# Kernel tuning notes

Measured on AMD Instinct MI355X. Metric: run time of the kernel, lower is better.

The kernel has to match this reference:

```python
import jax, jax.numpy as jnp
from jax import lax

D_MODEL = 1024
BATCH = 8
SEQ = 2048
DEPTH = 4
DEC_BATCH = 128
DEC_SEQ = 1
PAST_LEN = 16384

N_MIXERS = 3
EPS = 1e-6
POOL_WINDOWS = (2, 4, 8, 16)
POOL_GROUPS = len(POOL_WINDOWS)
D_POOL = 2 * D_MODEL
POOL_GW = D_POOL // POOL_GROUPS
POOL_HIST = max(POOL_WINDOWS) - 1
SGU_CHUNK = 128
D_SG = 2 * D_MODEL
SGU_GROUPS = 4
SGU_GW = D_SG // SGU_GROUPS
DN_DK = 128
DN_DV = 128
DN_HEADS = D_MODEL // DN_DK
DN_QK = DN_HEADS * DN_DK
DN_V = DN_HEADS * DN_DV
DN_CONV_CH = 2 * DN_QK + DN_V
DN_CONV = 4
DN_CHUNK = 64
DN_PROJ = DN_CONV_CH + DN_V + 2 * DN_HEADS


F32 = jnp.float32


def rmsnorm(x, gain):
    xf = x.astype(F32)
    y = xf * lax.rsqrt(jnp.mean(xf * xf, axis=-1, keepdims=True) + EPS)
    return (y * gain.astype(F32)).astype(x.dtype)


def l2norm(x):
    xf = x.astype(F32)
    return xf * lax.rsqrt(jnp.sum(xf * xf, axis=-1, keepdims=True) + EPS)


def pool_mixer(h, hist, start_pos, w_in, w_grp, scale, w_out):
    b, t, _ = h.shape
    xb, z = jnp.split(h @ w_in, 2, axis=-1)
    x_ext = jnp.concatenate([hist.astype(xb.dtype), xb], axis=1)
    cs = jnp.cumsum(jnp.pad(x_ext.astype(F32), ((0, 0), (1, 0), (0, 0))), axis=1)
    pos = start_pos + jnp.arange(t)
    means = []
    for gi, w in enumerate(POOL_WINDOWS):
        c0, c1 = gi * POOL_GW, (gi + 1) * POOL_GW
        win = cs[:, POOL_HIST + 1:POOL_HIST + 1 + t, c0:c1] - cs[:, POOL_HIST + 1 - w:POOL_HIST + 1 - w + t, c0:c1]
        cnt = jnp.minimum(pos + 1, w).astype(F32)
        means.append(win / cnt[None, :, None])
    pooled = jnp.concatenate(means, axis=-1) - xb.astype(F32)
    mixed = jnp.einsum('btgc,gcd->btgd', pooled.reshape(b, t, POOL_GROUPS, POOL_GW), w_grp.astype(F32))
    mixed = mixed.reshape(b, t, D_POOL) * scale.astype(F32) * jax.nn.silu(z.astype(F32))
    y = mixed.astype(h.dtype) @ w_out
    return y, x_ext[:, -POOL_HIST:]


def sgu_mixer(h, w_in, ln_g, ln_b, w_s, b_s, w_out):
    b, t, _ = h.shape
    u, v, z = jnp.split(h @ w_in, 3, axis=-1)
    u = jax.nn.gelu(u.astype(F32), approximate=False)
    v = jax.nn.gelu(v.astype(F32), approximate=False)
    mu = jnp.mean(v, axis=-1, keepdims=True)
    var = jnp.mean(jnp.square(v - mu), axis=-1, keepdims=True)
    v = (v - mu) * lax.rsqrt(var + EPS) * ln_g.astype(F32) + ln_b.astype(F32)
    n = -(-t // SGU_CHUNK)
    vp = jnp.pad(v, ((0, 0), (0, n * SGU_CHUNK - t), (0, 0))).reshape(b, n, SGU_CHUNK, SGU_GROUPS, SGU_GW)
    causal = jnp.tril(jnp.ones((SGU_CHUNK, SGU_CHUNK), dtype=bool))
    ws = jnp.where(causal, w_s.astype(F32), 0.0)
    s = jnp.einsum('gij,bnjgc->bnigc', ws, vp) + b_s.astype(F32).T[None, None, :, :, None]
    s = s.reshape(b, n * SGU_CHUNK, D_SG)[:, :t]
    y = (u * s * jax.nn.silu(z.astype(F32))).astype(h.dtype) @ w_out
    return y, v.astype(h.dtype)


def gated_delta_chunked(q, k, v, g, beta, s0):
    b, t = q.shape[:2]
    n = -(-t // DN_CHUNK)
    pad = n * DN_CHUNK - t

    def to_chunks(a):
        a = jnp.pad(a, ((0, 0), (0, pad)) + ((0, 0),) * (a.ndim - 2))
        a = a.reshape((b, n, DN_CHUNK) + a.shape[2:])
        return jnp.moveaxis(jnp.moveaxis(a, 3, 2), 1, 0)

    qc, kc, vc, gc, bc = [to_chunks(a) for a in (q, k, v, g, beta)]
    gam = jnp.cumsum(gc, axis=-1)
    idx = jnp.arange(DN_CHUNK)
    incl = idx[:, None] >= idx[None, :]
    strict = idx[:, None] > idx[None, :]
    dec = jnp.exp(jnp.where(incl, gam[..., :, None] - gam[..., None, :], -jnp.inf))
    m = jnp.where(strict, bc[..., :, None] * jnp.einsum('nbhid,nbhjd->nbhij', kc, kc) * dec, 0.0)
    rhs = jnp.concatenate([bc[..., None] * vc, (bc * jnp.exp(gam))[..., None] * kc], axis=-1)
    sol = lax.linalg.triangular_solve(m + jnp.eye(DN_CHUNK, dtype=m.dtype), rhs,
                                      left_side=True, lower=True, unit_diagonal=True)
    u_val, w_k = sol[..., :DN_DV], sol[..., DN_DV:]
    qk = jnp.einsum('nbhid,nbhjd->nbhij', qc, kc) * dec
    q_dec = qc * jnp.exp(gam)[..., None]
    k_tail = kc * jnp.exp(gam[..., -1:] - gam)[..., None]
    a_last = jnp.exp(gam[..., -1])

    def step(s, xs):
        u_c, wk_c, qk_c, qd_c, kt_c, al_c = xs
        w = u_c - jnp.einsum('bhck,bhkv->bhcv', wk_c, s)
        o = jnp.einsum('bhck,bhkv->bhcv', qd_c, s) + jnp.einsum('bhij,bhjv->bhiv', qk_c, w)
        s = al_c[..., None, None] * s + jnp.einsum('bhck,bhcv->bhkv', kt_c, w)
        return s, o

    s_fin, o = lax.scan(step, s0.astype(F32), (u_val, w_k, qk, q_dec, k_tail, a_last))
    o = jnp.moveaxis(jnp.moveaxis(o, 0, 1), 2, 3)
    o = o.reshape(b, n * DN_CHUNK, DN_HEADS, DN_DV)[:, :t]
    return o, s_fin


def delta_mixer(h, conv_hist, s0, w_in, conv_w, a_log, dt_bias, o_gain, w_out):
    b, t, _ = h.shape
    proj = h @ w_in
    qkv = proj[..., :DN_CONV_CH]
    z = proj[..., DN_CONV_CH:DN_CONV_CH + DN_V]
    a = proj[..., DN_CONV_CH + DN_V:DN_CONV_CH + DN_V + DN_HEADS]
    bb = proj[..., DN_CONV_CH + DN_V + DN_HEADS:]
    x_ext = jnp.concatenate([conv_hist.astype(qkv.dtype), qkv], axis=1)
    cw = conv_w.astype(F32)
    conv = sum(x_ext[:, j:j + t].astype(F32) * cw[j] for j in range(DN_CONV))
    conv = jax.nn.silu(conv)
    q = l2norm(conv[..., :DN_QK].reshape(b, t, DN_HEADS, DN_DK)) * (DN_DK ** -0.5)
    k = l2norm(conv[..., DN_QK:2 * DN_QK].reshape(b, t, DN_HEADS, DN_DK))
    v = conv[..., 2 * DN_QK:].reshape(b, t, DN_HEADS, DN_DV)
    g = -jnp.exp(a_log.astype(F32)) * jax.nn.softplus(a.astype(F32) + dt_bias.astype(F32))
    beta = jax.nn.sigmoid(bb.astype(F32))
    o, s_new = gated_delta_chunked(q, k, v, g, beta, s0)
    o = rmsnorm(o, o_gain).reshape(b, t, DN_V) * jax.nn.silu(z.astype(F32))
    y = o.astype(h.dtype) @ w_out
    return y, x_ext[:, -(DN_CONV - 1):], s_new


def setup_inputs(seed: int = 0) -> dict:
    key = jax.random.key(seed)
    ks = iter(jax.random.split(key, 64))

    def nrm(shape, scale):
        return jax.random.normal(next(ks), shape, F32) * scale

    def gain(n):
        return 1.0 + nrm((n,), 0.02)

    def pool_params():
        return (nrm((D_MODEL, 2 * D_POOL), D_MODEL ** -0.5),
                nrm((POOL_GROUPS, POOL_GW, POOL_GW), POOL_GW ** -0.5),
                gain(D_POOL),
                nrm((D_POOL, D_MODEL), D_POOL ** -0.5))

    inp = {}
    inp["x_prompt"] = nrm((BATCH, SEQ, D_MODEL), 1.0)
    inp["x_sample"] = nrm((DEC_BATCH, DEC_SEQ, D_MODEL), 1.0)
    inp["state_pool_l0"] = nrm((DEC_BATCH, POOL_HIST, D_POOL), 1.0)
    inp["state_conv_l2"] = nrm((DEC_BATCH, DN_CONV - 1, DN_CONV_CH), 1.0)
    inp["state_delta_l2"] = nrm((DEC_BATCH, DN_HEADS, DN_DK, DN_DV), 0.3)
    inp["state_pool_l3"] = nrm((DEC_BATCH, POOL_HIST, D_POOL), 1.0)

    inp["l0_norm"] = gain(D_MODEL)
    p = pool_params()
    inp["l0_pool_w_in"], inp["l0_pool_w_grp"], inp["l0_pool_scale"], inp["l0_pool_w_out"] = p

    inp["l1_norm"] = gain(D_MODEL)
    inp["l1_sgu_w_in"] = nrm((D_MODEL, 3 * D_SG), D_MODEL ** -0.5)
    inp["l1_sgu_ln_g"] = gain(D_SG)
    inp["l1_sgu_ln_b"] = nrm((D_SG,), 0.02)
    inp["l1_sgu_w_s"] = nrm((SGU_GROUPS, SGU_CHUNK, SGU_CHUNK), SGU_CHUNK ** -0.5)
    inp["l1_sgu_b_s"] = nrm((SGU_GROUPS, SGU_CHUNK), 0.1)
    inp["l1_sgu_w_out"] = nrm((D_SG, D_MODEL), D_SG ** -0.5)

    inp["l2_norm"] = gain(D_MODEL)
    inp["l2_dn_w_in"] = nrm((D_MODEL, DN_PROJ), D_MODEL ** -0.5)
    inp["l2_dn_conv_w"] = nrm((DN_CONV, DN_CONV_CH), DN_CONV ** -0.5)
    inp["l2_dn_a_log"] = jnp.log(jax.random.uniform(next(ks), (DN_HEADS,), F32, 1.0, 16.0))
    dt = jnp.exp(jax.random.uniform(next(ks), (DN_HEADS,), F32) * (jnp.log(0.1) - jnp.log(0.001)) + jnp.log(0.001))
    inp["l2_dn_dt_bias"] = dt + jnp.log(-jnp.expm1(-dt))
    inp["l2_dn_o_gain"] = gain(DN_DV)
    inp["l2_dn_w_out"] = nrm((DN_V, D_MODEL), DN_V ** -0.5)

    inp["l3_norm"] = gain(D_MODEL)
    p = pool_params()
    inp["l3_pool_w_in"], inp["l3_pool_w_grp"], inp["l3_pool_scale"], inp["l3_pool_w_out"] = p

    inp["final_norm"] = gain(D_MODEL)
    return inp


def reference(x_prompt, x_sample, state_pool_l0, state_conv_l2, state_delta_l2, state_pool_l3,
              l0_norm, l0_pool_w_in, l0_pool_w_grp, l0_pool_scale, l0_pool_w_out,
              l1_norm, l1_sgu_w_in, l1_sgu_ln_g, l1_sgu_ln_b, l1_sgu_w_s, l1_sgu_b_s, l1_sgu_w_out,
              l2_norm, l2_dn_w_in, l2_dn_conv_w, l2_dn_a_log, l2_dn_dt_bias, l2_dn_o_gain, l2_dn_w_out,
              l3_norm, l3_pool_w_in, l3_pool_w_grp, l3_pool_scale, l3_pool_w_out,
              final_norm):
    norms = (l0_norm, l1_norm, l2_norm, l3_norm)
    layer_params = (
        (l0_pool_w_in, l0_pool_w_grp, l0_pool_scale, l0_pool_w_out),
        (l1_sgu_w_in, l1_sgu_ln_g, l1_sgu_ln_b, l1_sgu_w_s, l1_sgu_b_s, l1_sgu_w_out),
        (l2_dn_w_in, l2_dn_conv_w, l2_dn_a_log, l2_dn_dt_bias, l2_dn_o_gain, l2_dn_w_out),
        (l3_pool_w_in, l3_pool_w_grp, l3_pool_scale, l3_pool_w_out),
    )
    sample_states = ((state_pool_l0,), (), (state_conv_l2, state_delta_l2), (state_pool_l3,))
    bp = x_prompt.shape[0]
    xp, xs = x_prompt, x_sample
    new_states = []
    for i in range(DEPTH):
        hp = rmsnorm(xp, norms[i])
        hs = rmsnorm(xs, norms[i])
        prm = layer_params[i]
        kind = i % N_MIXERS
        if kind == 0:
            hist0 = jnp.zeros((bp, POOL_HIST, D_POOL), xp.dtype)
            yp, pool_p = pool_mixer(hp, hist0, 0, *prm)
            ys, pool_s = pool_mixer(hs, sample_states[i][0], PAST_LEN, *prm)
            new_states.append((pool_p, pool_s))
        elif kind == 1:
            yp, _ = sgu_mixer(hp, *prm)
            ys, v_s = sgu_mixer(hs, *prm)
            new_states.append((v_s,))
        else:
            conv0 = jnp.zeros((bp, DN_CONV - 1, DN_CONV_CH), xp.dtype)
            s0 = jnp.zeros((bp, DN_HEADS, DN_DK, DN_DV), F32)
            yp, conv_p, dn_p = delta_mixer(hp, conv0, s0, *prm)
            ys, conv_s, dn_s = delta_mixer(hs, sample_states[i][0], sample_states[i][1], *prm)
            new_states.append((conv_p, conv_s, dn_p, dn_s))
        xp = xp + yp
        xs = xs + ys
    y_prompt = rmsnorm(xp, final_norm)
    y_sample = rmsnorm(xs, final_norm)
    (pool0_p, pool0_s), (sgu1_s,), (conv2_p, conv2_s, dn2_p, dn2_s), (pool3_p, pool3_s) = new_states
    return (y_prompt, y_sample, pool0_p, pool0_s, sgu1_s, conv2_p, conv2_s, dn2_p, dn2_s, pool3_p, pool3_s)
```

## Files before the change

### kernel.hip

```cpp
#include <hip/hip_runtime.h>
#include <hip/hip_cooperative_groups.h>
#include <cstdio>
namespace cg = cooperative_groups;

#ifndef PH_MASK
#define PH_MASK 0x7fff
#endif
#ifndef MULTI_LAUNCH
#define MULTI_LAUNCH 0
#endif

typedef unsigned short u16;
using bf16x8 = __attribute__((ext_vector_type(8))) short;
using f32x4 = __attribute__((ext_vector_type(4))) float;
#define DI __device__ __forceinline__

constexpr int T = 16512;
constexpr int TP = 16384;
constexpr float EPS = 1e-6f;
constexpr int NPHASE = 15;
constexpr int LDS_BYTES = 73728;

constexpr size_t O_Y = 0;
constexpr size_t O_POOL0P = (size_t)T * 1024;
constexpr size_t O_POOL0S = O_POOL0P + 8 * 15 * 2048;
constexpr size_t O_SGUV = O_POOL0S + 128 * 15 * 2048;
constexpr size_t O_CONVP = O_SGUV + 128 * 2048;
constexpr size_t O_CONVS = O_CONVP + 8 * 3 * 3072;
constexpr size_t O_DNP = O_CONVS + 128 * 3 * 3072;
constexpr size_t O_DNS = O_DNP + 8 * 8 * 128 * 128;
constexpr size_t O_POOL3P = O_DNS + (size_t)128 * 8 * 128 * 128;
constexpr size_t O_POOL3S = O_POOL3P + 8 * 15 * 2048;

constexpr size_t W_0IN = 0;
constexpr size_t W_0GRP = W_0IN + (size_t)4096 * 1024 * 2;
constexpr size_t W_0OUT = W_0GRP + (size_t)4 * 512 * 512 * 2;
constexpr size_t W_1IN = W_0OUT + (size_t)1024 * 2048 * 2;
constexpr size_t W_1WS = W_1IN + (size_t)6144 * 1024 * 2;
constexpr size_t W_1OUT = W_1WS + (size_t)4 * 128 * 128 * 2;
constexpr size_t W_2IN = W_1OUT + (size_t)1024 * 2048 * 2;
constexpr size_t W_2OUT = W_2IN + (size_t)4224 * 1024 * 2;
constexpr size_t W_3IN = W_2OUT + (size_t)1024 * 1024 * 2;
constexpr size_t W_3GRP = W_3IN + (size_t)4096 * 1024 * 2;
constexpr size_t W_3OUT = W_3GRP + (size_t)4 * 512 * 512 * 2;
constexpr size_t W_A = W_3OUT + (size_t)1024 * 2048 * 2;
constexpr size_t ABC = (size_t)T * 2048 * 2;
constexpr size_t W_B = W_A + ABC;
constexpr size_t W_C = W_B + ABC;
constexpr size_t W_STAT = W_C + ABC;
constexpr size_t W_G = W_STAT + (size_t)15 * T * 4;
constexpr size_t W_BETA = W_G + (size_t)T * 8 * 4;
constexpr size_t W_ALAST = W_BETA + (size_t)T * 8 * 4;
constexpr size_t W_WSS = W_ALAST + 2048 * 4;
constexpr size_t W_KSS = W_WSS + 128 * 8 * 128 * 4;
constexpr size_t W_EGS = W_KSS + 128 * 8 * 128 * 4;
constexpr size_t W_END = W_EGS + 128 * 8 * 4;
constexpr size_t A_HALO = 0;
constexpr size_t A_KTT = A_HALO + (size_t)256 * 3 * 3072 * 2;
constexpr size_t A_QK = A_KTT + (size_t)2048 * 8192 * 2;

struct Params {
  const float* in[31];
  float* out;
  char* ws;
};

DI int TID() { int t = threadIdx.x; asm volatile("" : "+v"(t)); return t; }
DI float bf2f(u16 x) { return __uint_as_float(((unsigned)x) << 16); }
typedef __bf16 bf16v2_t __attribute__((ext_vector_type(2)));
typedef float f32v2_t __attribute__((ext_vector_type(2)));
DI unsigned pack2(float a, float b) {
  f32v2_t f = {a, b};
  bf16v2_t h = __builtin_convertvector(f, bf16v2_t);
  return __builtin_bit_cast(unsigned, h);
}
DI u16 f2bf(float x) { return (u16)(pack2(x, 0.f) & 0xffffu); }
DI void unpack8(const uint4& u, float* f) {
  f[0] = __uint_as_float(u.x << 16); f[1] = __uint_as_float(u.x & 0xffff0000u);
  f[2] = __uint_as_float(u.y << 16); f[3] = __uint_as_float(u.y & 0xffff0000u);
  f[4] = __uint_as_float(u.z << 16); f[5] = __uint_as_float(u.z & 0xffff0000u);
  f[6] = __uint_as_float(u.w << 16); f[7] = __uint_as_float(u.w & 0xffff0000u);
}
DI uint4 pack8(const float* f) {
  uint4 u;
  u.x = pack2(f[0], f[1]); u.y = pack2(f[2], f[3]); u.z = pack2(f[4], f[5]); u.w = pack2(f[6], f[7]);
  return u;
}
DI float silu_f(float x) { return x / (1.f + __expf(-x)); }
DI float gelu_f(float x) { return 0.5f * x * (1.f + erff(x * 0.70710678118654752f)); }
DI float wave_sum(float v) {
#pragma unroll
  for (int o = 32; o > 0; o >>= 1) v += __shfl_xor(v, o, 64);
  return v;
}
DI float sum8(float v) {
  v += __shfl_xor(v, 1, 64); v += __shfl_xor(v, 2, 64); v += __shfl_xor(v, 4, 64);
  return v;
}
DI float sum16(float v) {
  v += __shfl_xor(v, 1, 64); v += __shfl_xor(v, 2, 64); v += __shfl_xor(v, 4, 64); v += __shfl_xor(v, 8, 64);
  return v;
}

// ... 182 lines not shown
  u16* halo = (u16*)(ws + W_A + A_HALO);
  float* out = p.out;
  const float* a_log = p.in[21];
  const float* dt_bias = p.in[22];
  const size_t o_poolp = (layer == 0) ? O_POOL0P : O_POOL3P;
  const size_t o_pools = (layer == 0) ? O_POOL0S : O_POOL3S;
  for (int t = vb; t < 129 * NT; t += nb) {
    const int mt = t / NT, nt = t % NT;
    const u16* Ap = xb16 + (size_t)mt * 128 * 1024;
    const u16* Bp = Wt + (size_t)nt * 128 * 1024;
    auto aload = [&](int r, int k) -> uint4 { return *(const uint4*)(Ap + (size_t)r * 1024 + k); };
    auto bload = [&](int r, int k) -> uint4 { return *(const uint4*)(Bp + (size_t)r * 1024 + k); };
    auto epi = [&](int rl, int cl, const f32x4& v0, const f32x4& v1) {
      const int row = mt * 128 + rl, col = nt * 128 + cl;
      const float rs = rsqrtf(sumsq[row] * (1.f / 1024.f) + EPS);
      float v[8];
#pragma unroll
      for (int q = 0; q < 4; ++q) { v[q] = v0[q] * rs; v[4 + q] = v1[q] * rs; }
      if (KIND == 0) {
        if (col < 2048) {
          store8bf(Bb + (size_t)row * 2048 + col, v);
          if (row < TP) {
            const int tt = row & 2047, b = row >> 11;
            if (tt >= 2033) store8f(out + o_poolp + ((size_t)(b * 15 + tt - 2033) * 2048) + col, v);
          } else {
            store8f(out + o_pools + ((size_t)((row - TP) * 15 + 14) * 2048) + col, v);
          }
        } else {
#pragma unroll
          for (int q = 0; q < 8; ++q) v[q] = silu_f(v[q]);
          store8bf(Cb + (size_t)row * 2048 + (col - 2048), v);
        }
      } else if (KIND == 1) {
        if (col < 2048) {
#pragma unroll
          for (int q = 0; q < 8; ++q) v[q] = gelu_f(v[q]);
          store8bf(Ab + (size_t)row * 2048 + col, v);
        } else if (col < 4096) {
          float s1 = 0.f, s2 = 0.f;
#pragma unroll
          for (int q = 0; q < 8; ++q) { v[q] = gelu_f(v[q]); s1 += v[q]; s2 += v[q] * v[q]; }
          store8bf(Bb + (size_t)row * 2048 + (col - 2048), v);
          s1 = sum8(s1); s2 = sum8(s2);
          if ((__lane_id() & 7) == 0) { atomicAdd(&lnstat[row * 2], s1); atomicAdd(&lnstat[row * 2 + 1], s2); }
        } else {
#pragma unroll
          for (int q = 0; q < 8; ++q) v[q] = silu_f(v[q]);
          store8bf(Cb + (size_t)row * 2048 + (col - 4096), v);
        }
      } else {
        if (col < 3072) {
          if (col < 2048) store8bf(Bb + (size_t)row * 2048 + col, v);
          else store8bf(Cb + (size_t)row * 2048 + (col - 2048), v);
          if (row < TP) {
            const int tt = row & 2047, b = row >> 11;
            if (tt >= 2045) store8f(out + O_CONVP + ((size_t)(b * 3 + tt - 2045) * 3072) + col, v);
            if ((row & 63) >= 61) store8bf(halo + ((size_t)((row >> 6) * 3 + (row & 63) - 61) * 3072) + col, v);
          } else {
            store8f(out + O_CONVS + ((size_t)((row - TP) * 3 + 2) * 3072) + col, v);
          }
        } else if (col < 4096) {
#pragma unroll
          for (int q = 0; q < 8; ++q) v[q] = silu_f(v[q]);
          store8bf(Cb + (size_t)row * 2048 + 1024 + (col - 3072), v);
        } else if (col == 4096) {
#pragma unroll
          for (int q = 0; q < 8; ++q) {
            const float x = v[q] + dt_bias[q];
            const float sp = (x > 20.f) ? x : log1pf(__expf(x));
            v[q] = -__expf(a_log[q]) * sp;
          }
          store8f(Gb + (size_t)row * 8, v);
        } else if (col == 4104) {
#pragma unroll
          for (int q = 0; q < 8; ++q) v[q] = 1.f / (1.f + __expf(-v[q]));
          store8f(Betab + (size_t)row * 8, v);
        }
      }
    };
    gemm_tile(smem, 16, aload, bload, epi);
  }
}

DI void phase_poolgrp(const Params& p, char* smem, int vb, int nb, int layer) {
  char* ws = p.ws;
  const u16* Wg = (const u16*)(ws + (layer == 0 ? W_0GRP : W_3GRP));
  const float* hist = p.in[layer == 0 ? 2 : 5];
  u16* Ab = (u16*)(ws + W_A);
  const u16* Bb = (const u16*)(ws + W_B);
  const u16* Cb = (const u16*)(ws + W_C);
  for (int t = vb; t < 129 * 16; t += nb) {
    const int mt = t >> 4, g = (t >> 2) & 3, nt = t & 3;
    const int w = 2 << g;
    const u16* Bp = Wg + (size_t)g * 512 * 512 + (size_t)nt * 128 * 512;
    auto aload = [&](int rl, int k) -> uint4 {
      const int row = mt * 128 + rl, c = g * 512 + k;
      const u16* xp = Bb + (size_t)row * 2048 + c;
      float x0[8], s[8];
      unpack8(*(const uint4*)xp, x0);
#pragma unroll
      for (int q = 0; q < 8; ++q) s[q] = x0[q];
      float inv;
      if (row < TP) {
        const int tt = row & 2047;
        const int lim = min(w - 1, tt);
        for (int j = 1; j <= lim; ++j) {
          float y[8];
          unpack8(*(const uint4*)(xp - (size_t)j * 2048), y);
#pragma unroll
          for (int q = 0; q < 8; ++q) s[q] += y[q];
        }
        inv = 1.f / (float)(lim + 1);
      } else {
        const float* hp = hist + ((size_t)(row - TP) * 15) * 2048 + c;
        for (int j = 1; j < w; ++j) {
          const f32x4 y0 = *(const f32x4*)(hp + (size_t)(15 - j) * 2048);
          const f32x4 y1 = *(const f32x4*)(hp + (size_t)(15 - j) * 2048 + 4);
#pragma unroll
          for (int q = 0; q < 4; ++q) { s[q] += y0[q]; s[4 + q] += y1[q]; }
        }
        inv = 1.f / (float)w;
      }
#pragma unroll
      for (int q = 0; q < 8; ++q) s[q] = s[q] * inv - x0[q];
      return pack8(s);
    };
    auto bload = [&](int r, int k) -> uint4 { return *(const uint4*)(Bp + (size_t)r * 512 + k); };
    auto epi = [&](int rl, int cl, const f32x4& v0, const f32x4& v1) {
      const int row = mt * 128 + rl, col = g * 512 + nt * 128 + cl;
      float z[8], v[8];
      unpack8(*(const uint4*)(Cb + (size_t)row * 2048 + col), z);
#pragma unroll
      for (int q = 0; q < 4; ++q) { v[q] = v0[q] * z[q]; v[4 + q] = v1[q] * z[4 + q]; }
      store8bf(Ab + (size_t)row * 2048 + col, v);
    };
    gemm_tile(smem, 8, aload, bload, epi);
  }
}

template <int KIND>
DI void phase_outproj(const Params& p, char* smem, int vb, int nb, int layer) {
  char* ws = p.ws;
  const u16* Wt = (const u16*)(ws + (layer == 0 ? W_0OUT : layer == 1 ? W_1OUT : layer == 2 ? W_2OUT : W_3OUT));
  constexpr int KD = (KIND == 0) ? 2048 : 1024;
  const u16* Ab = (const u16*)(ws + W_A);
  const u16* Cb = (const u16*)(ws + W_C);
  const float* oss = (const float*)(ws + W_STAT) + (size_t)7 * T;
  const float* ogain = p.in[23];
  u16* xb16 = (u16*)(p.out + O_DNS);
  float* xres = p.out + O_Y;
  float* sumsq_next = (float*)(ws + W_STAT) + (size_t)(layer + 1) * T;
  const float* xp = p.in[0];
  const float* xs = p.in[1];
  for (int t = vb; t < 129 * 8; t += nb) {
    const int mt = t >> 3, nt = t & 7;
    const u16* Bp = Wt + (size_t)nt * 128 * KD;
    auto aload = [&](int rl, int k) -> uint4 {
      const int row = mt * 128 + rl;
      if (KIND == 0) {
        return *(const uint4*)(Ab + (size_t)row * 2048 + k);
      } else {
        const int h = k >> 7;
        float o[8], z[8];
        unpack8(*(const uint4*)(Cb + (size_t)row * 2048 + k), o);
        unpack8(*(const uint4*)(Cb + (size_t)row * 2048 + 1024 + k), z);
        const float rs = rsqrtf(oss[(size_t)row * 8 + h] * (1.f / 128.f) + EPS);
        const f32x4 g0 = *(const f32x4*)(ogain + (k & 127));
        const f32x4 g1 = *(const f32x4*)(ogain + (k & 127) + 4);
#pragma unroll
        for (int q = 0; q < 4; ++q) { o[q] = o[q] * rs * g0[q] * z[q]; o[4 + q] = o[4 + q] * rs * g1[q] * z[4 + q]; }
        return pack8(o);
      }
    };
    auto bload = [&](int r, int k) -> uint4 { return *(const uint4*)(Bp + (size_t)r * KD + k); };
    auto epi = [&](int rl, int cl, const f32x4& v0, const f32x4& v1) {
      const int row = mt * 128 + rl, col = nt * 128 + cl;
      const float* xo = (layer == 0) ? ((row < TP) ? xp + (size_t)row * 1024 + col : xs + (size_t)(row - TP) * 1024 + col)
                                     : xres + (size_t)row * 1024 + col;
      const f32x4 x0 = *(const f32x4*)xo, x1 = *(const f32x4*)(xo + 4);
      float v[8];
      float ss = 0.f;
#pragma unroll
      for (int q = 0; q < 4; ++q) { v[q] = x0[q] + v0[q]; v[4 + q] = x1[q] + v1[q]; }
#pragma unroll
      for (int q = 0; q < 8; ++q) ss += v[q] * v[q];
      store8f(xres + (size_t)row * 1024 + col, v);
      if (layer < 3) store8bf(xb16 + (size_t)row * 1024 + col, v);
      ss = sum8(ss);
      if ((__lane_id() & 7) == 0) atomicAdd(&sumsq_next[row], ss);
    };
    gemm_tile(smem, KD / 64, aload, bload, epi);
  }
}

DI void phase_spatial(const Params& p, char* smem, int vb, int nb) {
  char* ws = p.ws;
  const u16* W16 = (const u16*)(ws + W_1WS);
  u16* Ab = (u16*)(ws + W_A);
  const u16* Bb = (const u16*)(ws + W_B);
  const u16* Cb = (const u16*)(ws + W_C);
  const float* lnstat = (const float*)(ws + W_STAT) + (size_t)5 * T;
  const float* ln_g = p.in[13];
  const float* ln_b = p.in[14];
  const float* wsf = p.in[15];
  const float* b_s = p.in[16];
  for (int t = vb; t < 128 * 16; t += nb) {
    const int mt = t >> 4, g = (t >> 2) & 3, nt = t & 3;
    const u16* Ap = W16 + (size_t)g * 128 * 128;
    auto aload = [&](int r, int k) -> uint4 { return *(const uint4*)(Ap + (size_t)r * 128 + k); };
    auto bload = [&](int nl, int k) -> uint4 {
      const int c = g * 512 + nt * 128 + nl;
      const float lg = ln_g[c], lb = ln_b[c];
      float o[8];
#pragma unroll
      for (int jj = 0; jj < 8; ++jj) {
        const int row = mt * 128 + k + jj;
        const float x = bf2f(Bb[(size_t)row * 2048 + c]);
        const float2 stt = *(const float2*)(lnstat + (size_t)row * 2);
        const float mu = stt.x * (1.f / 2048.f);
        const float var = stt.y * (1.f / 2048.f) - mu * mu;
        o[jj] = (x - mu) * rsqrtf(var + EPS) * lg + lb;
      }
      return pack8(o);
    };
    auto epi = [&](int rl, int cl, const f32x4& v0, const f32x4& v1) {
      const int row = mt * 128 + rl, col = g * 512 + nt * 128 + cl;
      const float bs = b_s[g * 128 + rl];
      float u[8], z[8], v[8];
// ... 161 lines not shown

  const float* S0all = p.in[4];
  const float* chist = p.in[3];
  float* oss = (float*)(ws + W_STAT) + (size_t)7 * T;
  float* wss = (float*)(ws + W_WSS);
  float* kss = (float*)(ws + W_KSS);
  float* egs = (float*)(ws + W_EGS);
  float* qf = (float*)smem;
  float* kf = qf + 128;
  float* vf = kf + 128;
  float* red = vf + 128;
  for (int it = vb; it < 1024; it += nb) {
    const int b = it >> 3, h = it & 7, row = TP + b;
    __syncthreads();
    if (wid < 3) {
      const int part = wid;
      float y[2];
#pragma unroll
      for (int cc = 0; cc < 2; ++cc) {
        const int d = 2 * lane + cc;
        const int ch = part * 1024 + h * 128 + d;
        const float xn = (part < 2) ? bf2f(Bb[(size_t)row * 2048 + part * 1024 + h * 128 + d]) : bf2f(Cb[(size_t)row * 2048 + h * 128 + d]);
        float a = xn * cw[3 * 3072 + ch];
#pragma unroll
        for (int j = 0; j < 3; ++j) a += chist[((size_t)(b * 3 + j) * 3072) + ch] * cw[j * 3072 + ch];
        y[cc] = silu_f(a);
      }
      if (part < 2) {
        const float ss = wave_sum(y[0] * y[0] + y[1] * y[1]);
        const float sc = rsqrtf(ss + EPS) * (part == 0 ? 0.08838834764831845f : 1.f);
        y[0] *= sc; y[1] *= sc;
      }
      float* dst = (part == 0) ? qf : (part == 1 ? kf : vf);
      dst[2 * lane] = y[0]; dst[2 * lane + 1] = y[1];
    }
    __syncthreads();
    const float g = Gb[(size_t)row * 8 + h], beta = Betab[(size_t)row * 8 + h];
    const float eg = __expf(g);
    const float* S0 = S0all + (size_t)it * 16384;
    {
      const int c4 = tid & 31, rg = tid >> 5;
      float ks[4] = {0.f, 0.f, 0.f, 0.f}, qs[4] = {0.f, 0.f, 0.f, 0.f};
#pragma unroll 4
      for (int r = 0; r < 16; ++r) {
        const int dk = rg * 16 + r;
        const f32x4 s = *(const f32x4*)(S0 + dk * 128 + c4 * 4);
        const float kv = kf[dk], qv = qf[dk];
#pragma unroll
        for (int e = 0; e < 4; ++e) { ks[e] += kv * s[e]; qs[e] += qv * s[e]; }
      }
#pragma unroll
      for (int e = 0; e < 4; ++e) { red[rg * 128 + c4 * 4 + e] = ks[e]; red[1024 + rg * 128 + c4 * 4 + e] = qs[e]; }
    }
    const float qkdot = wave_sum(qf[lane] * kf[lane] + qf[lane + 64] * kf[lane + 64]);
    __syncthreads();
    if (tid < 128) {
      const int dv = tid;
      float kS = 0.f, qS = 0.f;
#pragma unroll
      for (int rg = 0; rg < 8; ++rg) { kS += red[rg * 128 + dv]; qS += red[1024 + rg * 128 + dv]; }
      const float w = beta * (vf[dv] - eg * kS);
      const float o = eg * qS + qkdot * w;
      Cb[(size_t)row * 2048 + h * 128 + dv] = f2bf(o);
      wss[(size_t)it * 128 + dv] = w;
      kss[(size_t)it * 128 + dv] = kf[dv];
      const float s2 = wave_sum(o * o);
      if (lane == 0) atomicAdd(&oss[(size_t)row * 8 + h], s2);
      if (tid == 0) egs[it] = eg;
    }
  }
}

DI void phase_scan(const Params& p, char* smem, int vb, int nb) {
  char* ws = p.ws;
  const int tid = TID(), lane = tid & 63, wid = tid >> 6, fr = lane & 15, fq = lane >> 4;
  const u16* Bb = (const u16*)(ws + W_B);
  u16* Cb = (u16*)(ws + W_C);
  const u16* KTT = (const u16*)(ws + W_A + A_KTT);
  const u16* QK = (const u16*)(ws + W_A + A_QK);
  const float* alast = (const float*)(ws + W_ALAST);
  float* oss = (float*)(ws + W_STAT) + (size_t)7 * T;
  u16* ST = (u16*)smem;
  u16* WT = ST + 32 * 136;
  for (int it = vb; it < 256; it += nb) {
    const int b = it >> 5, h = (it >> 2) & 7, sl = it & 3;
    f32x4 S[2][2];
#pragma unroll
    for (int mi = 0; mi < 2; ++mi)
#pragma unroll
      for (int ni = 0; ni < 2; ++ni) S[mi][ni] = f32x4{0.f, 0.f, 0.f, 0.f};
    __syncthreads();
    for (int i = tid; i < 32 * 136 / 2; i += 256) ((unsigned*)ST)[i] = 0u;
    __syncthreads();
#pragma unroll 1
    for (int n = 0; n < 32; ++n) {
      const int cgi = b * 32 + n, item8 = cgi * 8 + h, row0 = cgi * 64;
      const float al = alast[item8];
      const u16* wkp = Bb + (size_t)(row0 + 16 * wid + fr) * 2048 + 1024 + h * 128 + fq * 8;
      const u16* qdp = Bb + (size_t)(row0 + 16 * wid + fr) * 2048 + h * 128 + fq * 8;
      bf16x8 awk[4], aqd[4], aqk[2], akt[2][2];
#pragma unroll
      for (int ks = 0; ks < 4; ++ks) { awk[ks] = *(const bf16x8*)(wkp + ks * 32); aqd[ks] = *(const bf16x8*)(qdp + ks * 32); }
#pragma unroll
      for (int ks = 0; ks < 2; ++ks) aqk[ks] = *(const bf16x8*)(QK + (size_t)item8 * 4096 + (16 * wid + fr) * 64 + ks * 32 + fq * 8);
#pragma unroll
      for (int mi = 0; mi < 2; ++mi)
#pragma unroll
        for (int ks = 0; ks < 2; ++ks)
          akt[mi][ks] = *(const bf16x8*)(KTT + (size_t)item8 * 8192 + ((2 * wid + mi) * 16 + fr) * 64 + ks * 32 + fq * 8);
      u16* up = Cb + (size_t)(row0 + 16 * wid + fq * 4) * 2048 + h * 128 + sl * 32 + fr;
      float uu[2][4];
#pragma unroll
      for (int ni = 0; ni < 2; ++ni)
#pragma unroll
        for (int j = 0; j < 4; ++j) uu[ni][j] = bf2f(up[(size_t)j * 2048 + ni * 16]);
      bf16x8 bs[2][4];
#pragma unroll
      for (int ni = 0; ni < 2; ++ni)
#pragma unroll
        for (int ks = 0; ks < 4; ++ks) bs[ni][ks] = *(const bf16x8*)(ST + (ni * 16 + fr) * 136 + ks * 32 + fq * 8);
      f32x4 aw[2] = {f32x4{0.f, 0.f, 0.f, 0.f}, f32x4{0.f, 0.f, 0.f, 0.f}};
#pragma unroll
      for (int ks = 0; ks < 4; ++ks)
#pragma unroll
        for (int ni = 0; ni < 2; ++ni) aw[ni] = __builtin_amdgcn_mfma_f32_16x16x32_bf16(awk[ks], bs[ni][ks], aw[ni], 0, 0, 0);
#pragma unroll
      for (int ni = 0; ni < 2; ++ni) {
        uint2 pk;
        pk.x = pack2(uu[ni][0] - aw[ni][0], uu[ni][1] - aw[ni][1]);
        pk.y = pack2(uu[ni][2] - aw[ni][2], uu[ni][3] - aw[ni][3]);
        *(uint2*)(WT + (ni * 16 + fr) * 72 + 16 * wid + fq * 4) = pk;
      }
      __syncthreads();
      bf16x8 bw[2][2];
#pragma unroll
      for (int ni = 0; ni < 2; ++ni)
#pragma unroll
        for (int ks = 0; ks < 2; ++ks) bw[ni][ks] = *(const bf16x8*)(WT + (ni * 16 + fr) * 72 + ks * 32 + fq * 8);
      f32x4 ao[2] = {f32x4{0.f, 0.f, 0.f, 0.f}, f32x4{0.f, 0.f, 0.f, 0.f}};
#pragma unroll
      for (int ni = 0; ni < 2; ++ni) {
#pragma unroll
        for (int ks = 0; ks < 4; ++ks) ao[ni] = __builtin_amdgcn_mfma_f32_16x16x32_bf16(aqd[ks], bs[ni][ks], ao[ni], 0, 0, 0);
#pragma unroll
        for (int ks = 0; ks < 2; ++ks) ao[ni] = __builtin_amdgcn_mfma_f32_16x16x32_bf16(aqk[ks], bw[ni][ks], ao[ni], 0, 0, 0);
      }
#pragma unroll
      for (int j = 0; j < 4; ++j) {
        float s2 = ao[0][j] * ao[0][j] + ao[1][j] * ao[1][j];
        s2 = sum16(s2);
        if (fr == 0) atomicAdd(&oss[(size_t)(row0 + 16 * wid + fq * 4 + j) * 8 + h], s2);
#pragma unroll
        for (int ni = 0; ni < 2; ++ni) up[(size_t)j * 2048 + ni * 16] = f2bf(ao[ni][j]);
      }
#pragma unroll
      for (int mi = 0; mi < 2; ++mi)
#pragma unroll
        for (int ni = 0; ni < 2; ++ni) {
          S[mi][ni] = S[mi][ni] * al;
#pragma unroll
          for (int ks = 0; ks < 2; ++ks) S[mi][ni] = __builtin_amdgcn_mfma_f32_16x16x32_bf16(akt[mi][ks], bw[ni][ks], S[mi][ni], 0, 0, 0);
          uint2 pk;
          pk.x = pack2(S[mi][ni][0], S[mi][ni][1]);
          pk.y = pack2(S[mi][ni][2], S[mi][ni][3]);
          *(uint2*)(ST + (ni * 16 + fr) * 136 + (2 * wid + mi) * 16 + fq * 4) = pk;
        }
      __syncthreads();
    }
    float* dst = p.out + O_DNP + (size_t)(b * 8 + h) * 16384;
#pragma unroll
    for (int mi = 0; mi < 2; ++mi)
#pragma unroll
      for (int ni = 0; ni < 2; ++ni)
#pragma unroll
        for (int j = 0; j < 4; ++j) dst[((2 * wid + mi) * 16 + fq * 4 + j) * 128 + sl * 32 + ni * 16 + fr] = S[mi][ni][j];
  }
}

DI void phase_final(const Params& p, int vb, int nb) {
  char* ws = p.ws;
  const int gtid = vb * 256 + TID(), gn = nb * 256;
  const float* sumsq = (const float*)(ws + W_STAT) + (size_t)4 * T;
  const float* gain = p.in[30];
  float* y = p.out + O_Y;
  for (int i = gtid; i < T * 256; i += gn) {
    const int row = i >> 8, c = (i & 255) * 4;
    const float rs = rsqrtf(sumsq[row] * (1.f / 1024.f) + EPS);
    f32x4 v = *(const f32x4*)(y + (size_t)row * 1024 + c);
    const f32x4 g = *(const f32x4*)(gain + c);
#pragma unroll
    for (int q = 0; q < 4; ++q) v[q] = v[q] * rs * g[q];
    *(f32x4*)(y + (size_t)row * 1024 + c) = v;
  }
  const float* S0 = p.in[4];
  const float* wss = (const float*)(ws + W_WSS);
  const float* kss = (const float*)(ws + W_KSS);
  const float* egs = (const float*)(ws + W_EGS);
  float* dS = p.out + O_DNS;
  for (int i = gtid; i < 1024 * 4096; i += gn) {
    const int it = i >> 12, dk = (i >> 5) & 127, dv = (i & 31) * 4;
    const float eg = egs[it], kv = kss[it * 128 + dk];
    const f32x4 s = *(const f32x4*)(S0 + (size_t)i * 4);
    const f32x4 w = *(const f32x4*)(wss + it * 128 + dv);
    f32x4 o;
#pragma unroll
    for (int q = 0; q < 4; ++q) o[q] = eg * s[q] + kv * w[q];
    *(f32x4*)(dS + (size_t)i * 4) = o;
  }
}

__global__ void __launch_bounds__(256, 2) mega(Params p, int ph_lo, int ph_hi, int coop) {
  __shared__ __attribute__((aligned(16))) char smem[LDS_BYTES];
  const int nb = gridDim.x;
  const int bid = blockIdx.x;
  const int vb = ((nb & 7) == 0) ? ((bid & 7) * (nb >> 3) + (bid >> 3)) : bid;
#pragma unroll 1
  for (int ph = ph_lo; ph < ph_hi; ++ph) {
    Params q = p;
    int vbl = vb, nbl = nb;
    asm volatile("" : "+s"(q.ws), "+s"(q.out), "+s"(vbl), "+s"(nbl));
    switch (ph) {
      case 0: if (PH_MASK & (1 << 0)) phase_prep(q, smem, vbl, nbl); break;
      case 1: if (PH_MASK & (1 << 1)) phase_inproj<0>(q, smem, vbl, nbl, 0); break;
      case 2: if (PH_MASK & (1 << 2)) phase_poolgrp(q, smem, vbl, nbl, 0); break;
      case 3: if (PH_MASK & (1 << 3)) phase_outproj<0>(q, smem, vbl, nbl, 0); break;
      case 4: if (PH_MASK & (1 << 4)) phase_inproj<1>(q, smem, vbl, nbl, 1); break;
      case 5: if (PH_MASK & (1 << 5)) phase_spatial(q, smem, vbl, nbl); break;
      case 6: if (PH_MASK & (1 << 6)) phase_outproj<0>(q, smem, vbl, nbl, 1); break;
      case 7: if (PH_MASK & (1 << 7)) phase_inproj<2>(q, smem, vbl, nbl, 2); break;
      case 8: if (PH_MASK & (1 << 8)) phase_chunkprep(q, smem, vbl, nbl); break;
      case 9: if (PH_MASK & (1 << 9)) phase_scan(q, smem, vbl, nbl); break;
      case 10: if (PH_MASK & (1 << 10)) phase_outproj<1>(q, smem, vbl, nbl, 2); break;
      case 11: if (PH_MASK & (1 << 11)) phase_inproj<0>(q, smem, vbl, nbl, 3); break;
      case 12: if (PH_MASK & (1 << 12)) phase_poolgrp(q, smem, vbl, nbl, 3); break;
      case 13: if (PH_MASK & (1 << 13)) phase_outproj<0>(q, smem, vbl, nbl, 3); break;
      case 14: if (PH_MASK & (1 << 14)) phase_final(q, vbl, nbl); break;
      default: break;
    }
    if (coop && ph + 1 < ph_hi) cg::this_grid().sync();
  }
}

extern "C" void kernel_launch(void* const* d_in, const int* in_sizes, int n_in, void* d_out, int out_size, void* d_ws,
                              size_t ws_size, hipStream_t stream) {
  static int grid_blocks = 0;
  if (!grid_blocks) {
    int dev = 0, cus = 0, per_cu = 0;
    hipGetDevice(&dev);
    hipDeviceGetAttribute(&cus, hipDeviceAttributeMultiprocessorCount, dev);
    hipOccupancyMaxActiveBlocksPerMultiprocessor(&per_cu, mega, 256, 0);
    if (per_cu < 1) per_cu = 1;
    if (per_cu > 2) per_cu = 2;
    grid_blocks = cus * per_cu;
  }
  Params p{};
  for (int i = 0; i < 31; ++i) p.in[i] = (const float*)d_in[i];
  p.out = (float*)d_out;
  p.ws = (char*)d_ws;
  if (ws_size < W_END) { fprintf(stderr, "workspace too small: %zu < %zu\n", ws_size, (size_t)W_END); }
#if MULTI_LAUNCH
  for (int ph = 0; ph < NPHASE; ++ph) {
    hipLaunchKernelGGL(mega, dim3(grid_blocks), dim3(256), 0, stream, p, ph, ph + 1, 0);
  }
#else
  int lo = 0, hi = NPHASE, coop = 1;
  void* args[] = {&p, &lo, &hi, &coop};
  hipError_t e = hipLaunchCooperativeKernel((void*)mega, dim3(grid_blocks), dim3(256), args, 0, stream);
  if (e != hipSuccess) fprintf(stderr, "cooperative launch failed: %s (grid %d)\n", hipGetErrorString(e), grid_blocks);
#endif
}
```

Before: 4.534 ms.

## Precompute pooling averages in a sliding-window pass before the grouped GEMM

The pooling layers no longer rebuild the windowed mean inside the GEMM A-loader. A separate phase computes it once per element with a running sliding-window sum over 32-row segments and writes bf16 results to buffer A. The grouped GEMM then reads A directly and writes to B, and the output projection reads from B. This adds two grid-wide phases and extra global round-trips but removes redundant window re-summation repeated across the N-tiles. It also removes the PH_MASK guards, changes the scan block mapping to blockIdx, and adds a DUP_MASK debug relaunch option.

```diff
diff --git a/kernel.hip b/kernel.hip
--- a/kernel.hip
+++ b/kernel.hip
@@ -6,6 +6,9 @@
 #ifndef PH_MASK
 #define PH_MASK 0x7fff
 #endif
+#ifndef DUP_MASK
+#define DUP_MASK 0
+#endif
 #ifndef MULTI_LAUNCH
 #define MULTI_LAUNCH 0
 #endif
@@ -18,7 +21,7 @@
 constexpr int T = 16512;
 constexpr int TP = 16384;
 constexpr float EPS = 1e-6f;
-constexpr int NPHASE = 15;
+constexpr int NPHASE = 17;
 constexpr int LDS_BYTES = 73728;
 
 constexpr size_t O_Y = 0;
@@ -367,49 +370,78 @@
   }
 }
 
+DI void phase_poolpass(const Params& p, int vb, int nb, int layer) {
+  char* ws = p.ws;
+  const float* hist = p.in[layer == 0 ? 2 : 5];
+  u16* Ab = (u16*)(ws + W_A);
+  const u16* Bb = (const u16*)(ws + W_B);
+  const int gtid = vb * 256 + TID(), gn = nb * 256;
+  for (int i = gtid; i < 512 * 256; i += gn) {
+    const int c = (i & 255) * 8, seg = i >> 8;
+    const int row0 = seg * 32, t0 = row0 & 2047;
+    const int w = 2 << (c >> 9);
+    const u16* xp = Bb + (size_t)row0 * 2048 + c;
+    float s[8];
+#pragma unroll
+    for (int q = 0; q < 8; ++q) s[q] = 0.f;
+    const int lim = min(w, t0);
+    for (int j = 1; j <= lim; ++j) {
+      float y[8];
+      unpack8(*(const uint4*)(xp - (size_t)j * 2048), y);
+#pragma unroll
+      for (int q = 0; q < 8; ++q) s[q] += y[q];
+    }
+#pragma unroll 4
+    for (int r = 0; r < 32; ++r) {
+      const int t = t0 + r;
+      float x[8], o[8];
+      unpack8(*(const uint4*)(xp + (size_t)r * 2048), x);
+#pragma unroll
+      for (int q = 0; q < 8; ++q) s[q] += x[q];
+      if (t >= w) {
+        float y[8];
+        unpack8(*(const uint4*)(xp + (size_t)(r - w) * 2048), y);
+#pragma unroll
+        for (int q = 0; q < 8; ++q) s[q] -= y[q];
+      }
+      const float inv = 1.f / (float)min(t + 1, w);
+#pragma unroll
+      for (int q = 0; q < 8; ++q) o[q] = s[q] * inv - x[q];
+      store8bf(Ab + (size_t)(row0 + r) * 2048 + c, o);
+    }
+  }
+  for (int i = gtid; i < 128 * 256; i += gn) {
+    const int c = (i & 255) * 8, b = i >> 8, row = TP + b;
+    const int w = 2 << (c >> 9);
+    float x[8], s[8];
+    unpack8(*(const uint4*)(Bb + (size_t)row * 2048 + c), x);
+#pragma unroll
+    for (int q = 0; q < 8; ++q) s[q] = x[q];
+    const float* hp = hist + ((size_t)b * 15) * 2048 + c;
+    for (int j = 1; j < w; ++j) {
+      const f32x4 y0 = *(const f32x4*)(hp + (size_t)(15 - j) * 2048);
+      const f32x4 y1 = *(const f32x4*)(hp + (size_t)(15 - j) * 2048 + 4);
+#pragma unroll
+      for (int q = 0; q < 4; ++q) { s[q] += y0[q]; s[4 + q] += y1[q]; }
+    }
+    const float inv = 1.f / (float)w;
+#pragma unroll
+    for (int q = 0; q < 8; ++q) s[q] = s[q] * inv - x[q];
+    store8bf(Ab + (size_t)row * 2048 + c, s);
+  }
+}
+
 DI void phase_poolgrp(const Params& p, char* smem, int vb, int nb, int layer) {
   char* ws = p.ws;
   const u16* Wg = (const u16*)(ws + (layer == 0 ? W_0GRP : W_3GRP));
-  const float* hist = p.in[layer == 0 ? 2 : 5];
-  u16* Ab = (u16*)(ws + W_A);
-  const u16* Bb = (const u16*)(ws + W_B);
+  const u16* Ab = (const u16*)(ws + W_A);
+  u16* Bb = (u16*)(ws + W_B);
   const u16* Cb = (const u16*)(ws + W_C);
   for (int t = vb; t < 129 * 16; t += nb) {
     const int mt = t >> 4, g = (t >> 2) & 3, nt = t & 3;
-    const int w = 2 << g;
+    const u16* Ap = Ab + (size_t)mt * 128 * 2048 + g * 512;
     const u16* Bp = Wg + (size_t)g * 512 * 512 + (size_t)nt * 128 * 512;
-    auto aload = [&](int rl, int k) -> uint4 {
-      const int row = mt * 128 + rl, c = g * 512 + k;
-      const u16* xp = Bb + (size_t)row * 2048 + c;
-      float x0[8], s[8];
-      unpack8(*(const uint4*)xp, x0);
-#pragma unroll
-      for (int q = 0; q < 8; ++q) s[q] = x0[q];
-      float inv;
-      if (row < TP) {
-        const int tt = row & 2047;
-        const int lim = min(w - 1, tt);
-        for (int j = 1; j <= lim; ++j) {
-          float y[8];
-          unpack8(*(const uint4*)(xp - (size_t)j * 2048), y);
-#pragma unroll
-          for (int q = 0; q < 8; ++q) s[q] += y[q];
-        }
-        inv = 1.f / (float)(lim + 1);
-      } else {
-        const float* hp = hist + ((size_t)(row - TP) * 15) * 2048 + c;
-        for (int j = 1; j < w; ++j) {
-          const f32x4 y0 = *(const f32x4*)(hp + (size_t)(15 - j) * 2048);
-          const f32x4 y1 = *(const f32x4*)(hp + (size_t)(15 - j) * 2048 + 4);
-#pragma unroll
-          for (int q = 0; q < 4; ++q) { s[q] += y0[q]; s[4 + q] += y1[q]; }
-        }
-        inv = 1.f / (float)w;
-      }
-#pragma unroll
-      for (int q = 0; q < 8; ++q) s[q] = s[q] * inv - x0[q];
-      return pack8(s);
-    };
+    auto aload = [&](int r, int k) -> uint4 { return *(const uint4*)(Ap + (size_t)r * 2048 + k); };
     auto bload = [&](int r, int k) -> uint4 { return *(const uint4*)(Bp + (size_t)r * 512 + k); };
     auto epi = [&](int rl, int cl, const f32x4& v0, const f32x4& v1) {
       const int row = mt * 128 + rl, col = g * 512 + nt * 128 + cl;
@@ -417,18 +449,18 @@
       unpack8(*(const uint4*)(Cb + (size_t)row * 2048 + col), z);
 #pragma unroll
       for (int q = 0; q < 4; ++q) { v[q] = v0[q] * z[q]; v[4 + q] = v1[q] * z[4 + q]; }
-      store8bf(Ab + (size_t)row * 2048 + col, v);
+      store8bf(Bb + (size_t)row * 2048 + col, v);
     };
     gemm_tile(smem, 8, aload, bload, epi);
   }
 }
 
 template <int KIND>
-DI void phase_outproj(const Params& p, char* smem, int vb, int nb, int layer) {
+DI void phase_outproj(const Params& p, char* smem, int vb, int nb, int layer, bool from_b) {
   char* ws = p.ws;
   const u16* Wt = (const u16*)(ws + (layer == 0 ? W_0OUT : layer == 1 ? W_1OUT : layer == 2 ? W_2OUT : W_3OUT));
   constexpr int KD = (KIND == 0) ? 2048 : 1024;
-  const u16* Ab = (const u16*)(ws + W_A);
+  const u16* Ab = (const u16*)(ws + (from_b ? W_B : W_A));
   const u16* Cb = (const u16*)(ws + W_C);
   const float* oss = (const float*)(ws + W_STAT) + (size_t)7 * T;
   const float* ogain = p.in[23];
@@ -756,7 +788,7 @@
   float* oss = (float*)(ws + W_STAT) + (size_t)7 * T;
   u16* ST = (u16*)smem;
   u16* WT = ST + 32 * 136;
-  for (int it = vb; it < 256; it += nb) {
+  for (int it = blockIdx.x; it < 256; it += nb) {
     const int b = it >> 5, h = (it >> 2) & 7, sl = it & 3;
     f32x4 S[2][2];
 #pragma unroll
@@ -894,21 +926,23 @@
     int vbl = vb, nbl = nb;
     asm volatile("" : "+s"(q.ws), "+s"(q.out), "+s"(vbl), "+s"(nbl));
     switch (ph) {
-      case 0: if (PH_MASK & (1 << 0)) phase_prep(q, smem, vbl, nbl); break;
-      case 1: if (PH_MASK & (1 << 1)) phase_inproj<0>(q, smem, vbl, nbl, 0); break;
-      case 2: if (PH_MASK & (1 << 2)) phase_poolgrp(q, smem, vbl, nbl, 0); break;
-      case 3: if (PH_MASK & (1 << 3)) phase_outproj<0>(q, smem, vbl, nbl, 0); break;
-      case 4: if (PH_MASK & (1 << 4)) phase_inproj<1>(q, smem, vbl, nbl, 1); break;
-      case 5: if (PH_MASK & (1 << 5)) phase_spatial(q, smem, vbl, nbl); break;
-      case 6: if (PH_MASK & (1 << 6)) phase_outproj<0>(q, smem, vbl, nbl, 1); break;
-      case 7: if (PH_MASK & (1 << 7)) phase_inproj<2>(q, smem, vbl, nbl, 2); break;
-      case 8: if (PH_MASK & (1 << 8)) phase_chunkprep(q, smem, vbl, nbl); break;
-      case 9: if (PH_MASK & (1 << 9)) phase_scan(q, smem, vbl, nbl); break;
-      case 10: if (PH_MASK & (1 << 10)) phase_outproj<1>(q, smem, vbl, nbl, 2); break;
-      case 11: if (PH_MASK & (1 << 11)) phase_inproj<0>(q, smem, vbl, nbl, 3); break;
-      case 12: if (PH_MASK & (1 << 12)) phase_poolgrp(q, smem, vbl, nbl, 3); break;
-      case 13: if (PH_MASK & (1 << 13)) phase_outproj<0>(q, smem, vbl, nbl, 3); break;
-      case 14: if (PH_MASK & (1 << 14)) phase_final(q, vbl, nbl); break;
+      case 0: phase_prep(q, smem, vbl, nbl); break;
+      case 1: phase_inproj<0>(q, smem, vbl, nbl, 0); break;
+      case 2: phase_poolpass(q, vbl, nbl, 0); break;
+      case 3: phase_poolgrp(q, smem, vbl, nbl, 0); break;
+      case 4: phase_outproj<0>(q, smem, vbl, nbl, 0, true); break;
+      case 5: phase_inproj<1>(q, smem, vbl, nbl, 1); break;
+      case 6: phase_spatial(q, smem, vbl, nbl); break;
+      case 7: phase_outproj<0>(q, smem, vbl, nbl, 1, false); break;
+      case 8: phase_inproj<2>(q, smem, vbl, nbl, 2); break;
+      case 9: phase_chunkprep(q, smem, vbl, nbl); break;
+      case 10: phase_scan(q, smem, vbl, nbl); break;
+      case 11: phase_outproj<1>(q, smem, vbl, nbl, 2, false); break;
+      case 12: phase_inproj<0>(q, smem, vbl, nbl, 3); break;
+      case 13: phase_poolpass(q, vbl, nbl, 3); break;
+      case 14: phase_poolgrp(q, smem, vbl, nbl, 3); break;
+      case 15: phase_outproj<0>(q, smem, vbl, nbl, 3, true); break;
+      case 16: phase_final(q, vbl, nbl); break;
       default: break;
     }
     if (coop && ph + 1 < ph_hi) cg::this_grid().sync();
@@ -934,7 +968,8 @@
   if (ws_size < W_END) { fprintf(stderr, "workspace too small: %zu < %zu\n", ws_size, (size_t)W_END); }
 #if MULTI_LAUNCH
   for (int ph = 0; ph < NPHASE; ++ph) {
-    hipLaunchKernelGGL(mega, dim3(grid_blocks), dim3(256), 0, stream, p, ph, ph + 1, 0);
+    for (int rep = 0; rep < 1 + ((DUP_MASK >> ph) & 1); ++rep)
+      hipLaunchKernelGGL(mega, dim3(grid_blocks), dim3(256), 0, stream, p, ph, ph + 1, 0);
   }
 #else
   int lo = 0, hi = NPHASE, coop = 1;
```

Result: faster. 3.801 ms (-16.2%).
